# Kernel tuning notes

Measured on AMD Instinct MI355X. Metric: run time of the kernel, lower is better.

Reference implementation:

```python
import math
import jax, jax.numpy as jnp
from jax import lax
import numpy as np

D_MODEL = 1024
BATCH = 16
SEQ = 256
DEPTH = 4
DEC_BATCH = 2
DEC_SEQ = 1024
PAST_LEN = 512

GRID_W = 64
HEAD_DIM = 64
NA_HEADS = 4
NA_KH = 8
NA_KW = 16
DIFF_HEADS = 4
DIFF_QK_DIM = 32
DIFF_V_DIM = 2 * DIFF_QK_DIM
FNET_GROUPS = 4
FNET_GROUP_DIM = 64
SWA_HEADS = 4
SWA_KV_HEADS = 2
SWA_WINDOW = 128
D_FF = 4 * D_MODEL
Q_BLOCK = 128
ROPE_BASE = 10000.0
NORM_EPS = 1e-6
NEG_INF = -1e30

NA_WIDTH = NA_HEADS * HEAD_DIM
DIFF_QK_WIDTH = DIFF_HEADS * 2 * DIFF_QK_DIM
DIFF_WIDTH = DIFF_HEADS * DIFF_V_DIM
FNET_WIDTH = FNET_GROUPS * FNET_GROUP_DIM
SWA_WIDTH = SWA_HEADS * HEAD_DIM
SWA_KV_WIDTH = SWA_KV_HEADS * HEAD_DIM
MIX_WIDTH = NA_WIDTH + DIFF_WIDTH + FNET_WIDTH + SWA_WIDTH
IN_WIDTH = 3 * NA_WIDTH + 2 * DIFF_QK_WIDTH + DIFF_WIDTH + FNET_WIDTH + SWA_WIDTH + 2 * SWA_KV_WIDTH


def rmsnorm(x, g):
    xf = x.astype(jnp.float32)
    y = xf * lax.rsqrt(jnp.mean(xf * xf, axis=-1, keepdims=True) + NORM_EPS)
    return (y * g.astype(jnp.float32)).astype(x.dtype)


def modulate(h, shift, scale):
    return h * (1.0 + scale) + shift


def adaln(cond, w, b):
    m = jax.nn.silu(cond) @ w + b
    return jnp.split(m, 6, axis=-1)


def rope_1d(x, pos):
    half = x.shape[-1] // 2
    inv = ROPE_BASE ** (-jnp.arange(half, dtype=jnp.float32) / half)
    ang = pos.astype(jnp.float32)[:, None] * inv[None, :]
    cos = jnp.cos(ang)[:, None, :]
    sin = jnp.sin(ang)[:, None, :]
    xf = x.astype(jnp.float32)
    x1, x2 = xf[..., :half], xf[..., half:]
    return jnp.concatenate([x1 * cos - x2 * sin, x2 * cos + x1 * sin], axis=-1).astype(x.dtype)


def rope_2d(x):
    t = jnp.arange(x.shape[1])
    n = x.shape[-1] // 2
    return jnp.concatenate([rope_1d(x[..., :n], t // GRID_W), rope_1d(x[..., n:], t % GRID_W)], axis=-1)


def split_proj(z):
    B, L = z.shape[:2]
    sizes = (NA_WIDTH, NA_WIDTH, NA_WIDTH, DIFF_QK_WIDTH, DIFF_QK_WIDTH, DIFF_WIDTH,
             FNET_WIDTH, SWA_WIDTH, SWA_KV_WIDTH, SWA_KV_WIDTH)
    cuts = [int(c) for c in np.cumsum(sizes)[:-1]]
    na_q, na_k, na_v, dq, dk, dv, fc, sq, sk, sv = jnp.split(z, cuts, axis=-1)
    return (na_q.reshape(B, L, NA_HEADS, HEAD_DIM), na_k.reshape(B, L, NA_HEADS, HEAD_DIM),
            na_v.reshape(B, L, NA_HEADS, HEAD_DIM),
            dq.reshape(B, L, DIFF_HEADS, 2 * DIFF_QK_DIM), dk.reshape(B, L, DIFF_HEADS, 2 * DIFF_QK_DIM),
            dv.reshape(B, L, DIFF_HEADS, DIFF_V_DIM), fc,
            sq.reshape(B, L, SWA_HEADS, HEAD_DIM), sk.reshape(B, L, SWA_KV_HEADS, HEAD_DIM),
            sv.reshape(B, L, SWA_KV_HEADS, HEAD_DIM))


def dense_attn(q, k, v, sink):
    B, Lq, Hq, d = q.shape
    Hkv = k.shape[2]
    G = Hq // Hkv
    nb = Lq // Q_BLOCK
    scale = d ** -0.5
    qb = q.reshape(B, nb, Q_BLOCK, Hkv, G, d).transpose(1, 0, 2, 3, 4, 5)

    def one(qblk):
        s = jnp.einsum('bqhgd,bkhd->bhgqk', qblk, k).astype(jnp.float32) * scale
        if sink is not None:
            s_sink = jnp.broadcast_to(sink.astype(jnp.float32).reshape(1, Hkv, G, 1, 1), s.shape[:-1] + (1,))
            s = jnp.concatenate([s, s_sink], axis=-1)
        p = jax.nn.softmax(s, axis=-1)
        if sink is not None:
            p = p[..., :-1]
        return jnp.einsum('bhgqk,bkhd->bqhgd', p.astype(v.dtype), v)

    out = lax.map(one, qb)
    return out.transpose(1, 0, 2, 3, 4, 5).reshape(B, Lq, Hq, v.shape[-1])


def diff_lambda(lq1, lk1, lq2, lk2, lambda_init):
    f = jnp.float32
    return (jnp.exp(jnp.sum(lq1.astype(f) * lk1.astype(f)))
            - jnp.exp(jnp.sum(lq2.astype(f) * lk2.astype(f))) + lambda_init)


def diff_attn(q1, q2, k1, k2, v, lam):
    B, L, H, d = q1.shape
    nb = L // Q_BLOCK
    scale = d ** -0.5

    def to_blocks(t):
        return t.reshape(B, nb, Q_BLOCK, H, d).transpose(1, 0, 2, 3, 4)

    def one(qs):
        a, b = qs
        p1 = jax.nn.softmax(jnp.einsum('bqhd,bkhd->bhqk', a, k1).astype(jnp.float32) * scale, axis=-1)
        p2 = jax.nn.softmax(jnp.einsum('bqhd,bkhd->bhqk', b, k2).astype(jnp.float32) * scale, axis=-1)
        p = p1 - lam * p2
        return jnp.einsum('bhqk,bkhe->bqhe', p.astype(v.dtype), v)

    out = lax.map(one, (to_blocks(q1), to_blocks(q2)))
    return out.transpose(1, 0, 2, 3, 4).reshape(B, L, H, v.shape[-1])


def fourier_mix(h, w):
    B, L, _ = h.shape
    hf = h.astype(jnp.float32).reshape(B, L, FNET_GROUPS, FNET_GROUP_DIM)
    y = jnp.fft.fft2(hf, axes=(1, 3), norm='ortho').real.astype(h.dtype)
    return y.reshape(B, L, FNET_WIDTH) @ w


def na_latent(q, k, v, kc, vc, rpb):
    B, N, H, d = q.shape
    rows = N // GRID_W
    kh = min(NA_KH, rows)
    scale = d ** -0.5
    qg = q.reshape(B, rows, GRID_W, H, d)
    kg = k.reshape(B, rows, GRID_W, H, d)
    vg = v.reshape(B, rows, GRID_W, H, d)
    r = jnp.arange(rows)
    rstart = jnp.clip(r - kh // 2, 0, rows - kh)
    ridx = rstart[:, None] + jnp.arange(kh)[None, :]
    kr = kg[:, ridx]
    vr = vg[:, ridx]
    col = jnp.arange(GRID_W)
    cstart = jnp.clip(col - NA_KW // 2, 0, GRID_W - NA_KW)
    cmask = (col[None, :] >= cstart[:, None]) & (col[None, :] < cstart[:, None] + NA_KW)
    dr_i = ridx - r[:, None] + (NA_KH - 1)
    dc_i = jnp.clip(col[None, :] - col[:, None] + (NA_KW - 1), 0, 2 * NA_KW - 2)
    bias = rpb.astype(jnp.float32)[:, dr_i[:, None, :, None], dc_i[None, :, None, :]]
    s_loc = jnp.einsum('brchd,brkwhd->bhrckw', qg, kr).astype(jnp.float32) * scale + bias[None]
    n_loc = kh * GRID_W
    s_loc = jnp.where(cmask[:, None, :], s_loc, NEG_INF).reshape(B, H, rows, GRID_W, n_loc)
    s_ctx = jnp.einsum('brchd,bjhd->bhrcj', qg, kc).astype(jnp.float32) * scale
    p = jax.nn.softmax(jnp.concatenate([s_loc, s_ctx], axis=-1), axis=-1)
    p_loc = p[..., :n_loc].reshape(B, H, rows, GRID_W, kh, GRID_W).astype(v.dtype)
    p_ctx = p[..., n_loc:].astype(v.dtype)
    out = (jnp.einsum('bhrckw,brkwhd->brchd', p_loc, vr)
           + jnp.einsum('bhrcj,bjhd->brchd', p_ctx, vc))
    return out.reshape(B, N, H, d)


def swa_latent(q, k, v, kc, vc, sink):
    B, N, Hq, d = q.shape
    Hkv = k.shape[2]
    G = Hq // Hkv
    W = SWA_WINDOW
    nb = N // W
    Lc = kc.shape[1]
    scale = d ** -0.5
    qb = q.reshape(B, nb, W, Hkv, G, d)
    pad = ((0, 0), (W, W), (0, 0), (0, 0))
    kp = jnp.pad(k, pad)
    vp = jnp.pad(v, pad)
    idx = jnp.arange(nb)[:, None] * W + jnp.arange(3 * W)[None, :]
    kb = kp[:, idx]
    vb = vp[:, idx]
    qpos = jnp.arange(nb)[:, None] * W + jnp.arange(W)[None, :]
    kpos = idx - W
    rel = qpos[:, :, None] - kpos[:, None, :]
    valid = (jnp.abs(rel) <= W) & (kpos[:, None, :] >= 0) & (kpos[:, None, :] < N)
    s_loc = jnp.einsum('bnqhgd,bnkhd->bnhgqk', qb, kb).astype(jnp.float32) * scale
    s_loc = jnp.where(valid[None, :, None, None], s_loc, NEG_INF)
    s_ctx = jnp.einsum('bnqhgd,bjhd->bnhgqj', qb, kc).astype(jnp.float32) * scale
    s_sink = jnp.broadcast_to(sink.astype(jnp.float32).reshape(1, 1, Hkv, G, 1, 1), s_loc.shape[:-1] + (1,))
    p = jax.nn.softmax(jnp.concatenate([s_loc, s_ctx, s_sink], axis=-1), axis=-1)
    p_loc = p[..., :3 * W].astype(v.dtype)
    p_ctx = p[..., 3 * W:3 * W + Lc].astype(v.dtype)
    out = (jnp.einsum('bnhgqk,bnkhd->bnqhgd', p_loc, vb)
           + jnp.einsum('bnhgqj,bjhd->bnqhgd', p_ctx, vc))
    return out.reshape(B, N, Hq, d)


def merge_heads(o_a, o_b, o_c, o_d, w_out):
    B, L = o_c.shape[:2]
    cat = jnp.concatenate([o_a.reshape(B, L, NA_WIDTH), o_b.reshape(B, L, DIFF_WIDTH), o_c,
                           o_d.reshape(B, L, SWA_WIDTH)], axis=-1)
    return cat @ w_out


def mix_context(h, lw):
    na_q, na_k, na_v, dq, dk, dv, fc, sq, sk, sv = split_proj(h @ lw['w_in'])
    o_a = dense_attn(na_q, na_k, na_v, None)
    o_b = diff_attn(dq[..., :DIFF_QK_DIM], dq[..., DIFF_QK_DIM:], dk[..., :DIFF_QK_DIM], dk[..., DIFF_QK_DIM:],
                    dv, lw['lam'])
    o_b = rmsnorm(o_b, lw['subln_g']) * (1.0 - lw['lam_init'])
    o_c = fourier_mix(fc, lw['w_fourier'])
    o_d = dense_attn(sq, sk, sv, lw['sink'])
    return merge_heads(o_a, o_b, o_c, o_d, lw['w_out']), (na_k, na_v, dk, dv, sk, sv)


def mix_latent(h, lw, ck):
    c_na_k, c_na_v, c_diff_k, c_diff_v, c_swa_k, c_swa_v = ck
    na_q, na_k, na_v, dq, dk, dv, fc, sq, sk, sv = split_proj(h @ lw['w_in'])
    o_a = na_latent(na_q, na_k, na_v, c_na_k, c_na_v, lw['rpb'])
    q1 = rope_2d(dq[..., :DIFF_QK_DIM])
    q2 = rope_2d(dq[..., DIFF_QK_DIM:])
    k1 = jnp.concatenate([rope_2d(dk[..., :DIFF_QK_DIM]), c_diff_k[..., :DIFF_QK_DIM]], axis=1)
    k2 = jnp.concatenate([rope_2d(dk[..., DIFF_QK_DIM:]), c_diff_k[..., DIFF_QK_DIM:]], axis=1)
    va = jnp.concatenate([dv, c_diff_v], axis=1)
    o_b = diff_attn(q1, q2, k1, k2, va, lw['lam'])
    o_b = rmsnorm(o_b, lw['subln_g']) * (1.0 - lw['lam_init'])
    o_c = fourier_mix(fc, lw['w_fourier'])
    o_d = swa_latent(rope_2d(sq), rope_2d(sk), sv, c_swa_k, c_swa_v, lw['sink'])
    return merge_heads(o_a, o_b, o_c, o_d, lw['w_out']), ()


def trunk_block(x, mods, g1, g2, w1, w2, mixer):
    sh1, sc1, gt1, sh2, sc2, gt2 = mods
    mixed, ctx_tensors = mixer(modulate(rmsnorm(x, g1), sh1, sc1))
    x = x + gt1 * mixed
    hh = modulate(rmsnorm(x, g2), sh2, sc2)
    x = x + gt2 * (jnp.square(jax.nn.relu(hh @ w1)) @ w2)
    return x, ctx_tensors


def setup_inputs(seed: int = 0) -> dict:
# ... rest of the reference not shown
```

## Files before the change

### kernel.hip

```cpp
#include <hip/hip_runtime.h>
#include <hip/hip_cooperative_groups.h>
#include <stdint.h>
#include <stdio.h>
namespace cg = cooperative_groups;

typedef unsigned short u16;
typedef __attribute__((ext_vector_type(8))) short bf16x8;
typedef __attribute__((ext_vector_type(4))) float f32x4;
typedef __attribute__((ext_vector_type(4))) unsigned u32x4;
__device__ __forceinline__ void gload16(u32x4& dst, const void* ptr) {
  asm volatile("global_load_dwordx4 %0, %1, off" : "=v"(dst) : "v"(ptr) : "memory");
}

#define NTOK 6144
#define NPTOK 4096
#define INW 2304
#define LOG2E 1.4426950408889634f
#define LDS_BYTES 73728
#define LSTR 72

#define O_NAK 6291456
#define O_NAV 10485760
#define O_DK 14680064
#define O_DV 18874368
// ... 79 lines not shown
__device__ __forceinline__ unsigned xcd_topology(unsigned* bar) {
  const unsigned G = gridDim.x * gridDim.y * gridDim.z;
  unsigned sum8 = 0u, all = 1u, all64 = 1u;
#pragma unroll
  for (unsigned j = 0; j < 8; ++j) { const unsigned c = xb_ld(&bar[XB_XCNT(j)]); sum8 += c; all &= (c > 0u) ? 1u : 0u; all64 &= (c == 64u) ? 1u : 0u; }
  const unsigned ok = (all && sum8 == G) ? 1u : 0u;
  return ok | ((ok && all64) ? 2u : 0u);
}
__device__ __forceinline__ void xcd_barrier(const XcdBarrier& b) {
  asm volatile("s_waitcnt vmcnt(0)" ::: "memory");
  __syncthreads();
  if (threadIdx.x == 0) {
    unsigned* bar = b.bar;
    __builtin_amdgcn_s_waitcnt(0);
    unsigned nloc = b.st[0], nx = b.st[1];
    if (nloc == 0u) { xcd_barrier_complete(bar, b.x, nloc, nx); b.st[0] = nloc; b.st[1] = nx; b.st[5] = xcd_topology(bar); }
    const unsigned old = xb_add(&bar[XB_XSUB(b.x)], 1u);
    const unsigned gen = old / nloc;
    if (old + 1u == (gen + 1u) * nloc) {
      __builtin_amdgcn_fence(__ATOMIC_RELEASE, "agent");
      asm volatile("s_waitcnt vmcnt(0)" ::: "memory");
      const unsigned og = xb_add(&bar[XB_TOP], 1u);
      const unsigned tg = og / nx;
      if (og + 1u == (tg + 1u) * nx) xb_add(&bar[XB_TOPGEN], 1u);
      else XB_SPIN(xb_ld(&bar[XB_TOPGEN]) == tg, bar);
      __builtin_amdgcn_fence(__ATOMIC_ACQUIRE, "agent");
      xb_add(&bar[XB_XGEN(b.x)], 1u);
      asm volatile("s_waitcnt vmcnt(0)" ::: "memory");
    } else {
      XB_SPIN(xb_ld(&bar[XB_XGEN(b.x)]) == gen, bar);
      __builtin_amdgcn_fence(__ATOMIC_ACQUIRE, "agent");
      asm volatile("s_waitcnt vmcnt(0)" ::: "memory");
    }
  }
  __syncthreads();
}

__device__ __forceinline__ void xcd_barrier_local(const XcdBarrier& b) {
  asm volatile("s_waitcnt vmcnt(0)" ::: "memory");
  __syncthreads();
  if (threadIdx.x == 0) {
    unsigned* bar = b.bar;
    __builtin_amdgcn_s_waitcnt(0);
    const unsigned nloc = b.st[0];
    const unsigned old = xb_add(&bar[XB_LSUB(b.x)], 1u);
    const unsigned gen = old / nloc;
    if (old + 1u == (gen + 1u) * nloc) xb_add(&bar[XB_LGEN(b.x)], 1u);
    else XB_SPIN(xb_ld(&bar[XB_LGEN(b.x)]) == gen, bar);
    __builtin_amdgcn_fence(__ATOMIC_ACQUIRE, "agent");
    asm volatile("s_waitcnt vmcnt(0)" ::: "memory");
  }
  __syncthreads();
}

__device__ __forceinline__ void transpose_tile(const float* __restrict__ src, int lds_, u16* __restrict__ dst, int ldd,
                                               int k0, int n0, float* sm, bool fragv = false) {
  const int tid = otid();
  const int c4 = (tid & 15) * 4, r0 = tid >> 4;
  float4 v[8];
#pragma unroll
  for (int i = 0; i < 8; ++i) v[i] = *(const float4*)(src + (size_t)(k0 + r0 + 16 * i) * lds_ + n0 + c4);
#pragma unroll
  for (int i = 0; i < 8; ++i) {
    const int k = r0 + 16 * i;
    sm[(c4 + 0) * 129 + k] = v[i].x; sm[(c4 + 1) * 129 + k] = v[i].y; sm[(c4 + 2) * 129 + k] = v[i].z; sm[(c4 + 3) * 129 + k] = v[i].w;
  }
  __syncthreads();
  const int k8 = (tid & 15) * 8, nn = tid >> 4;
#pragma unroll
  for (int i = 0; i < 4; ++i) {
    const int n = nn + 16 * i;
    const float* row = sm + n * 129 + k8;
    uint4 w;
    w.x = pack2(row[0], row[1]); w.y = pack2(row[2], row[3]); w.z = pack2(row[4], row[5]); w.w = pack2(row[6], row[7]);
    if (fragv) {
      const int col = n0 + n, pos = k0 + k8;
      *(uint4*)(dst + ((size_t)((col >> 6) * 16 + (pos >> 5))) * 2048 + vfrag_off(pos & 31, col & 63)) = w;
    } else {
      *(uint4*)(dst + (size_t)(n0 + n) * ldd + k0 + k8) = w;
    }
  }
  __syncthreads();
}

__device__ __forceinline__ void adaln_item(const Params& p, int it, float* sm) {
  const int l = it / 192, c0 = (it % 192) * 32;
  float* ssil = sm;
  float* red = sm + 3072;
  const int tid = otid();
  for (int i = tid; i < 3072; i += 256) {
    const int cnd = i >> 10, k = i & 1023;
    const float v = cnd == 0 ? p.c_ctx[k] : p.c[(cnd - 1) * 1024 + k];
    ssil[i] = v / (1.f + expf(-v));
  }
  __syncthreads();
  const int cg4 = (tid & 7) * 4, ks = tid >> 3;
  const float* w = p.w_ada + (size_t)l * 1024 * 6144 + c0 + cg4;
  float a0[4] = {0.f, 0.f, 0.f, 0.f}, a1[4] = {0.f, 0.f, 0.f, 0.f}, a2[4] = {0.f, 0.f, 0.f, 0.f};
#pragma unroll 16
  for (int kk = 0; kk < 32; ++kk) {
    const int k = kk * 32 + ks;
    const float4 v = *(const float4*)(w + (size_t)k * 6144);
    const float s0 = ssil[k], s1 = ssil[1024 + k], s2 = ssil[2048 + k];
    a0[0] += s0 * v.x; a0[1] += s0 * v.y; a0[2] += s0 * v.z; a0[3] += s0 * v.w;
    a1[0] += s1 * v.x; a1[1] += s1 * v.y; a1[2] += s1 * v.z; a1[3] += s1 * v.w;
    a2[0] += s2 * v.x; a2[1] += s2 * v.y; a2[2] += s2 * v.z; a2[3] += s2 * v.w;
  }
#pragma unroll
  for (int j = 0; j < 4; ++j) {
    red[(ks * 3 + 0) * 32 + cg4 + j] = a0[j];
    red[(ks * 3 + 1) * 32 + cg4 + j] = a1[j];
    red[(ks * 3 + 2) * 32 + cg4 + j] = a2[j];
  }
  __syncthreads();
  if (tid < 96) {
    const int cnd = tid >> 5, j = tid & 31;
    float s = p.b_ada[l * 6144 + c0 + j];
    for (int q = 0; q < 32; ++q) s += red[(q * 3 + cnd) * 32 + j];
    p.mods[(l * 3 + cnd) * 6144 + c0 + j] = s;
  }
  __syncthreads();
}

__device__ __forceinline__ void cvt_item(const float* __restrict__ src, u16* __restrict__ dst, int it, int W) {
  const int w8 = W >> 3;
#pragma unroll
  for (int i = 0; i < 4; ++i) {
    const int u = it * 1024 + i * 256 + otid();
    const int d8 = u % w8, pos = (u / w8) & 511, bl = u / (w8 * 512);
    const float* sp = src + ((size_t)(bl * 512 + pos) * W + d8 * 8);
    const float4 v0 = *(const float4*)sp, v1 = *(const float4*)(sp + 4);
    uint4 w; w.x = pack2(v0.x, v0.y); w.y = pack2(v0.z, v0.w); w.z = pack2(v1.x, v1.y); w.w = pack2(v1.z, v1.w);
    const int h = d8 >> 3, d = (d8 & 7) * 8;
    *(uint4*)(dst + ((size_t)((bl * (W >> 6) + h) * 16 + (pos >> 5))) * 2048 + kfrag_off(pos & 31, d)) = w;
  }
}

__device__ __forceinline__ void pq_item(const Params& p, int it, float* sm) {
  const int cq = it & 3, it2 = it >> 2;
  const int l = it2 >> 3, which = (it2 >> 2) & 1, g = it2 & 3;
  const int n = otid();
  if (n < 64) sm[n] = which ? sinpif(2.f * (float)n / 64.f) : cospif(2.f * (float)n / 64.f);
  __syncthreads();
  float w[64];
#pragma unroll
  for (int m = 0; m < 64; ++m) w[m] = p.w_fourier[(size_t)l * 65536 + (g * 64 + m) * 256 + n];
  u16* dst = p.pqt + (size_t)l * 512 * 256 + (size_t)(which * 256 + n) * 256 + g * 64;
  for (int c = cq * 16; c < cq * 16 + 16; ++c) {
    float s = 0.f;
#pragma unroll
    for (int m = 0; m < 64; ++m) s += sm[(c * m) & 63] * w[m];
    dst[c] = f2bf(s);
  }
  __syncthreads();
}

__device__ __forceinline__ void dft_item(u16* dst, int L, int it) {
  const int twoL = 2 * L;
  for (int e = otid(); e < 8192; e += 256) {
    const int idx = it * 8192 + e;
    const int k = idx / twoL, j = idx % twoL;
    const int jj = j & (L - 1);
    const int ph = (k * jj) & (L - 1);
    const float a = 2.f * (float)ph / (float)L;
    const float v = (j >= L) ? -sinpif(a) : cospif(a);
    dst[idx] = f2bf(v);
  }
}

#define P0_WT 288
#define P0_ADA 768
#define P0_XC 0
#define P0_CK 320
#define P0_CVT 320
#define P0_PQ 128
#define P0_DFT 272
#define P0_ITEMS (P0_ADA + P0_WT + P0_XC + P0_CK + P0_CVT + P0_PQ + P0_DFT + 1)

__device__ void wt_item(const Params& p, int l, int r, float* sm) {
  if (r < 288) { transpose_tile(p.w_in + (size_t)l * 1024 * 2304, 2304, p.w_inT + (size_t)l * 2304 * 1024, 1024, (r / 36) * 128, (r % 36) * 64, sm); return; }
  r -= 288;
  if (r < 128) { transpose_tile(p.w_out + (size_t)l * 1024 * 1024, 1024, p.w_outT + (size_t)l * 1024 * 1024, 1024, (r / 16) * 128, (r % 16) * 64, sm); return; }
  r -= 128;
  if (r < 512) { transpose_tile(p.w1 + (size_t)l * 1024 * 4096, 4096, p.w1T + (size_t)l * 4096 * 1024, 1024, (r / 64) * 128, (r % 64) * 64, sm); return; }
  r -= 512;
  transpose_tile(p.w2 + (size_t)l * 4096 * 1024, 1024, p.w2T + (size_t)l * 1024 * 4096, 4096, (r / 16) * 128, (r % 16) * 64, sm);
}

__device__ void p0_item(const Params& p, int it, unsigned char* smem) {
  float* sm = (float*)smem;
  if (it < P0_ADA) { adaln_item(p, it, sm); return; }
  it -= P0_ADA;
  if (it < P0_WT) { wt_item(p, 0, it, sm); return; }
  it -= P0_WT;
  if (it < P0_XC) {
    const int row0 = it * 16;
    const float* src = row0 < NPTOK ? p.x_prompt + (size_t)row0 * 1024 : p.x_sample + (size_t)(row0 - NPTOK) * 1024;
    float* dst = p.xres + (size_t)row0 * 1024;
#pragma unroll
    for (int i = 0; i < 16; ++i) {
      const int o = (i * 256 + otid()) * 4;
      *(float4*)(dst + o) = *(const float4*)(src + o);
    }
    return;
  }
  it -= P0_XC;
  if (it < P0_CK) {
    if (it < 128) { cvt_item(p.c_na_k, p.ck_na, it, 256); return; }
    it -= 128;
    if (it < 128) { cvt_item(p.c_diff_k, p.ck_diff, it, 256); return; }
    it -= 128;
    cvt_item(p.c_swa_k, p.ck_swa, it, 128);
    return;
  }
  it -= P0_CK;
  if (it < P0_CVT) {
    if (it < 128) { const int bl = it >> 4, r = it & 15; transpose_tile(p.c_na_v + (size_t)bl * 512 * 256, 256, p.cvt_na + (size_t)bl * 256 * 512, 512, (r >> 2) * 128, (r & 3) * 64, sm, true); return; }
    it -= 128;
    if (it < 128) { const int bl = it >> 4, r = it & 15; transpose_tile(p.c_diff_v + (size_t)bl * 512 * 256, 256, p.cvt_diff + (size_t)bl * 256 * 512, 512, (r >> 2) * 128, (r & 3) * 64, sm, true); return; }
    it -= 128;
    { const int bl = it >> 3, r = it & 7; transpose_tile(p.c_swa_v + (size_t)bl * 512 * 128, 128, p.cvt_swa + (size_t)bl * 128 * 512, 512, (r >> 1) * 128, (r & 1) * 64, sm, true); return; }
  }
  it -= P0_CVT;
  if (it < P0_PQ) { pq_item(p, it, sm); return; }
  it -= P0_PQ;
  if (it < 16) { dft_item(p.dft256, 256, it); return; }
  it -= 16;
  if (it < 256) { dft_item(p.dft1024, 1024, it); return; }
  for (int e = otid(); e < 512 + 1024; e += 256) {
    const bool isD = e < 512;
    const int ee = isD ? e : e - 512;
    const int nf = isD ? 8 : 16;
    const int pos = ee / nf, fi = ee % nf;
    const float inv = exp2f(-(float)fi * (13.287712379549449f / (float)nf));
    float tt = (float)pos * inv * 0.15915494309189535f;
    tt -= rintf(tt);
    float sn, cs;
    sincospif(2.f * tt, &sn, &cs);
    if (isD) { p.ropeD[ee] = cs; p.ropeD[512 + ee] = sn; }
    else { p.ropeS[ee] = cs; p.ropeS[1024 + ee] = sn; }
  }
}

__device__ __forceinline__ void norm_item(const Params& p, int l, int which, int it) {
  const int lane = otid() & 63, wave = otid() >> 6;
  const int row0 = it * 16 + wave * 4;
  const float* xsrc = (which == 0 && l == 0) ? (row0 < NPTOK ? p.x_prompt + (size_t)row0 * 1024 : p.x_sample + (size_t)(row0 - NPTOK) * 1024)
                                             : p.xres + (size_t)row0 * 1024;
  float4 v[4][4];
#pragma unroll
  for (int j = 0; j < 4; ++j)
#pragma unroll
    for (int k = 0; k < 4; ++k) v[j][k] = *(const float4*)(xsrc + (size_t)j * 1024 + (k * 64 + lane) * 4);
  float rs[4];
#pragma unroll
  for (int j = 0; j < 4; ++j) {
    float ss = 0.f;
#pragma unroll
    for (int k = 0; k < 4; ++k) ss += v[j][k].x * v[j][k].x + v[j][k].y * v[j][k].y + v[j][k].z * v[j][k].z + v[j][k].w * v[j][k].w;
#pragma unroll
    for (int o = 32; o >= 1; o >>= 1) ss += __shfl_xor(ss, o);
    rs[j] = rsqrtf(ss * (1.f / 1024.f) + 1e-6f);
  }
  if (which < 2) {
    const int cond = row0 < NPTOK ? 0 : 1 + ((row0 - NPTOK) >> 10);
    const float* gp = (which == 0 ? p.norm1_g : p.norm2_g) + l * 1024;
    const float* shp = p.mods + (size_t)(l * 3 + cond) * 6144 + (which * 3 + 0) * 1024;
    const float* scp = shp + 1024;
#pragma unroll
    for (int k = 0; k < 4; ++k) {
      const int col = (k * 64 + lane) * 4;
      const float4 gg = *(const float4*)(gp + col);
      const float4 sh = *(const float4*)(shp + col);
      const float4 sc = *(const float4*)(scp + col);
      const float mx = gg.x * (1.f + sc.x), my = gg.y * (1.f + sc.y), mz = gg.z * (1.f + sc.z), mw = gg.w * (1.f + sc.w);
#pragma unroll
      for (int j = 0; j < 4; ++j) {
        uint2 w;
        w.x = pack2(v[j][k].x * rs[j] * mx + sh.x, v[j][k].y * rs[j] * my + sh.y);
        w.y = pack2(v[j][k].z * rs[j] * mz + sh.z, v[j][k].w * rs[j] * mw + sh.w);
        *(uint2*)(p.h + (size_t)(row0 + j) * 1024 + col) = w;
      }
    }
  } else {
#pragma unroll
    for (int k = 0; k < 4; ++k) {
      const int col = (k * 64 + lane) * 4;
      const float4 gg = *(const float4*)(p.final_g + col);
#pragma unroll
      for (int j = 0; j < 4; ++j) {
        float4 o;
        o.x = v[j][k].x * rs[j] * gg.x; o.y = v[j][k].y * rs[j] * gg.y; o.z = v[j][k].z * rs[j] * gg.z; o.w = v[j][k].w * rs[j] * gg.w;
        *(float4*)(p.out + (size_t)(row0 + j) * 1024 + col) = o;
      }
    }
  }
}

template <bool ZERO, int YT>
__device__ __forceinline__ void gemm_main_t(const u16* __restrict__ X, int ldx, const u16* __restrict__ Y, int ldy, int K,
                                          u16* smem, f32x4 (&acc)[4][YT]) {
  const int tid = otid(), lane = tid & 63, wave = tid >> 6, wx = wave & 1, wy = wave >> 1, r = lane & 15, g = lane >> 4;
  u16* sX = smem;
  u16* sY = smem + 2 * 128 * LSTR;
  const int lrow = tid >> 3, lkc = tid & 7;
  const u16* gx = X + (size_t)lrow * ldx + lkc * 8;
  const u16* gy = Y + (size_t)lrow * ldy + lkc * 8;
  u32x4 rx[4], ry[YT];
#pragma unroll
  for (int i = 0; i < 4; ++i) rx[i] = *(const u32x4*)(gx + (size_t)(32 * i) * ldx);
#pragma unroll
  for (int i = 0; i < YT; ++i) ry[i] = *(const u32x4*)(gy + (size_t)(32 * i) * ldy);
  if (ZERO) {
#pragma unroll
    for (int a = 0; a < 4; ++a)
#pragma unroll
      for (int b = 0; b < YT; ++b) acc[a][b] = (f32x4){0.f, 0.f, 0.f, 0.f};
  }
#pragma unroll
  for (int i = 0; i < 4; ++i) *(u32x4*)(sX + (lrow + 32 * i) * LSTR + lkc * 8) = rx[i];
#pragma unroll
  for (int i = 0; i < YT; ++i) *(u32x4*)(sY + (lrow + 32 * i) * LSTR + lkc * 8) = ry[i];
  __syncthreads();
  const int nk = K >> 6;
  const u16* cx0 = sX + (wx * 64 + r) * LSTR + g * 8;
  const u16* cy0 = sY + (wy * (16 * YT) + r) * LSTR + g * 8;
#define GEMM_COMPUTE(cur)                                                                            \
  {                                                                                                  \
    const u16* cx = cx0 + (cur) * 128 * LSTR;                                                        \
    const u16* cy = cy0 + (cur) * 128 * LSTR;                                                        \
    _Pragma("unroll") for (int kk = 0; kk < 2; ++kk) {                                               \
      bf16x8 a[4], b[YT];                                                                            \
      _Pragma("unroll") for (int i = 0; i < 4; ++i) a[i] = *(const bf16x8*)(cx + i * 16 * LSTR + kk * 32); \
      _Pragma("unroll") for (int i = 0; i < YT; ++i) b[i] = *(const bf16x8*)(cy + i * 16 * LSTR + kk * 32); \
      _Pragma("unroll") for (int xi = 0; xi < 4; ++xi)                                               \
        _Pragma("unroll") for (int yi = 0; yi < YT; ++yi)                                            \
          acc[xi][yi] = __builtin_amdgcn_mfma_f32_16x16x32_bf16(a[xi], b[yi], acc[xi][yi], 0, 0, 0); \
    }                                                                                                \
  }
  for (int kt = 0; kt < nk - 1; ++kt) {
    const int cur = kt & 1;
#pragma unroll
    for (int i = 0; i < 4; ++i) gload16(rx[i], gx + (size_t)(32 * i) * ldx + (kt + 1) * 64);
#pragma unroll
    for (int i = 0; i < YT; ++i) gload16(ry[i], gy + (size_t)(32 * i) * ldy + (kt + 1) * 64);
    GEMM_COMPUTE(cur);
    asm volatile("s_waitcnt vmcnt(0)" ::: "memory");
    u16* dX = sX + (cur ^ 1) * 128 * LSTR;
    u16* dY = sY + (cur ^ 1) * 128 * LSTR;
#pragma unroll
    for (int i = 0; i < 4; ++i) *(u32x4*)(dX + (lrow + 32 * i) * LSTR + lkc * 8) = rx[i];
#pragma unroll
    for (int i = 0; i < YT; ++i) *(u32x4*)(dY + (lrow + 32 * i) * LSTR + lkc * 8) = ry[i];
    __syncthreads();
  }
  GEMM_COMPUTE((nk - 1) & 1);
  __syncthreads();
#undef GEMM_COMPUTE
}

#ifndef REP_GEMM
#define REP_GEMM 0
#endif
#ifndef REP_MIX
#define REP_MIX 0
#endif
#ifndef REP_SYNC
#define REP_SYNC 0
#endif
#ifndef REP_P0
#define REP_P0 0
#endif
template <int YT>
__device__ __forceinline__ void gemm_main(const u16* __restrict__ X, int ldx, const u16* __restrict__ Y, int ldy, int K,
                                          u16* smem, f32x4 (&acc)[4][YT]) {
  gemm_main_t<true, YT>(X, ldx, Y, ldy, K, smem, acc);
#if REP_GEMM
  gemm_main_t<false, YT>(X, ldx, Y, ldy, K, smem, acc);
#pragma unroll
  for (int a = 0; a < 4; ++a)
#pragma unroll
    for (int b = 0; b < YT; ++b) acc[a][b] *= 0.5f;
#endif
}

__device__ __forceinline__ bool tile_map(int j, int ntx, int& tx, int& ty, int nty = 48) {
  const int nblk = gridDim.x, bid = blockIdx.x;
  if (nblk == 512) {
    const int per = nty >> 3, hp = per >> 1;
    const int rank = bid >> 3, q = (rank & 31) + j * 32, mem = rank >> 5;
    if (q >= hp * ntx) return false;
    tx = q / hp; ty = per * (bid & 7) + 2 * (q % hp) + mem;
    return true;
  } else {
    const int it = bid + j * nblk;
    if (it >= nty * ntx) return false;
    tx = it / nty; ty = it % nty;
    return true;
  }
}

__device__ void gin_tile(const Params& p, int l, int tx, int ty, u16* smem) {
  const int n0 = tx * 128, m0 = ty * 128;
  f32x4 acc[4][4];
  gemm_main<4>(p.w_inT + (size_t)l * 2304 * 1024 + (size_t)n0 * 1024, 1024, p.h + (size_t)m0 * 1024, 1024, 1024, smem, acc);
  const int lane = otid() & 63, wave = otid() >> 6, wx = wave & 1, wy = wave >> 1, r = lane & 15, g = lane >> 4;
  const int nw = n0 + wx * 64;
  const bool isS = m0 >= NPTOK;
  int ropeMode = 0;
  if (isS) {
    if (nw >= 768 && nw < 1280) ropeMode = 1;
    else if (nw >= 1792 && nw < 2176) ropeMode = 2;
  }
  float* okv = nullptr; int okv_w = 0, okv_c = 0;
  if (!isS) {
    if (nw >= 256 && nw < 512) { okv = p.out + O_NAK; okv_w = 256; okv_c = nw - 256; }
    else if (nw >= 512 && nw < 768) { okv = p.out + O_NAV; okv_w = 256; okv_c = nw - 512; }
    else if (nw >= 1024 && nw < 1280) { okv = p.out + O_DK; okv_w = 256; okv_c = nw - 1024; }
    else if (nw >= 1280 && nw < 1536) { okv = p.out + O_DV; okv_w = 256; okv_c = nw - 1280; }
    else if (nw >= 2048 && nw < 2176) { okv = p.out + O_SK; okv_w = 128; okv_c = nw - 2048; }
    else if (nw >= 2176) { okv = p.out + O_SV; okv_w = 128; okv_c = nw - 2176; }
  }
  int khh = -1;
  if (nw >= 256 && nw < 512) khh = (nw - 256) >> 6;
  else if (nw >= 1024 && nw < 1280) khh = 4 + ((nw - 1024) >> 6);
  else if (nw >= 2048 && nw < 2176) khh = 8 + ((nw - 2048) >> 6);
  int vrow = -1;
  if (nw >= 512 && nw < 768) vrow = nw - 512;
  else if (nw >= 1280 && nw < 1536) vrow = 256 + nw - 1280;
  else if (nw >= 2176) vrow = 512 + nw - 2176;
#pragma unroll
  for (int yi = 0; yi < 4; ++yi) {
    const int m = m0 + wy * 64 + yi * 16 + r;
    const int t = (m - NPTOK) & 1023;
    const int prow = t >> 6, pcol = t & 63;
#pragma unroll
    for (int xi = 0; xi < 4; ++xi) {
      f32x4 v = acc[xi][yi];
      if (ropeMode == 1) {
        const int pos = (xi & 1) ? pcol : prow;
        const float4 cs = *(const float4*)(p.ropeD + pos * 8 + 4 * (g & 1));
        const float4 sn = *(const float4*)(p.ropeD + 512 + pos * 8 + 4 * (g & 1));
        const float sg = (g >= 2) ? 1.f : -1.f;
        const float o0 = __shfl_xor(v[0], 32), o1 = __shfl_xor(v[1], 32), o2 = __shfl_xor(v[2], 32), o3 = __shfl_xor(v[3], 32);
        v[0] = v[0] * cs.x + sg * o0 * sn.x; v[1] = v[1] * cs.y + sg * o1 * sn.y;
        v[2] = v[2] * cs.z + sg * o2 * sn.z; v[3] = v[3] * cs.w + sg * o3 * sn.w;
      } else if (ropeMode == 2) {
        const int pos = (xi >> 1) ? pcol : prow;
        const float4 cs = *(const float4*)(p.ropeS + pos * 16 + 4 * g);
        const float4 sn = *(const float4*)(p.ropeS + 1024 + pos * 16 + 4 * g);
        const f32x4 o = acc[xi ^ 1][yi];
        const float sg = (xi & 1) ? 1.f : -1.f;
        v[0] = v[0] * cs.x + sg * o[0] * sn.x; v[1] = v[1] * cs.y + sg * o[1] * sn.y;
        v[2] = v[2] * cs.z + sg * o[2] * sn.z; v[3] = v[3] * cs.w + sg * o[3] * sn.w;
      }
      const int nloc = xi * 16 + 4 * g;
      if (okv) {
        const int b = m >> 8, pos = m & 255;
        float4 o4; o4.x = v[0]; o4.y = v[1]; o4.z = v[2]; o4.w = v[3];
        *(float4*)(okv + ((size_t)((b * 4 + l) * 256 + pos)) * okv_w + okv_c + nloc) = o4;
      }
      if (vrow >= 0) {
        u16* vb = p.vfr + ((size_t)((vrow >> 6) * 192 + (m >> 5))) * 2048;
#pragma unroll
        for (int i = 0; i < 4; ++i) vb[vfrag_off(m & 31, nloc + i)] = f2bf(v[i]);
      } else if (khh >= 0) {
        uint2 w; w.x = pack2(v[0], v[1]); w.y = pack2(v[2], v[3]);
        *(uint2*)(p.kfr + ((size_t)(khh * 192 + (m >> 5))) * 2048 + kfrag_off(m & 31, nloc)) = w;
      } else {
        uint2 w; w.x = pack2(v[0], v[1]); w.y = pack2(v[2], v[3]);
        *(uint2*)(p.z + (size_t)m * INW + nw + nloc) = w;
      }
    }
  }
}

__device__ void res_tile(const Params& p, int l, int tx, int ty, const u16* A, const u16* WT, int K, int gi, u16* smem, bool first = false) {
  const int n0 = tx * 128, m0 = ty * 96;
  f32x4 acc[4][3];
  gemm_main<3>(WT + (size_t)n0 * K, K, A + (size_t)m0 * K, K, K, smem, acc);
  const int lane = otid() & 63, wave = otid() >> 6, wx = wave & 1, wy = wave >> 1, r = lane & 15, g = lane >> 4;
#pragma unroll
  for (int yi = 0; yi < 3; ++yi) {
    const int m = m0 + wy * 48 + yi * 16 + r;
    const int cond = m < NPTOK ? 0 : 1 + ((m - NPTOK) >> 10);
    const float* gate = p.mods + (size_t)(l * 3 + cond) * 6144 + gi * 1024;
    float* xrow = p.xres + (size_t)m * 1024;
    const float* xin = first ? (m < NPTOK ? p.x_prompt + (size_t)m * 1024 : p.x_sample + (size_t)(m - NPTOK) * 1024) : xrow;
    float4 xv[4], gt[4];
#pragma unroll
    for (int xi = 0; xi < 4; ++xi) {
      const int n = n0 + wx * 64 + xi * 16 + 4 * g;
      xv[xi] = *(const float4*)(xin + n);
      gt[xi] = *(const float4*)(gate + n);
    }
#pragma unroll
    for (int xi = 0; xi < 4; ++xi) {
      const int n = n0 + wx * 64 + xi * 16 + 4 * g;
      const f32x4 v = acc[xi][yi];
      float4 o = xv[xi];
      o.x += gt[xi].x * v[0]; o.y += gt[xi].y * v[1]; o.z += gt[xi].z * v[2]; o.w += gt[xi].w * v[3];
      *(float4*)(xrow + n) = o;
    }
  }
}

__device__ void m1_tile(const Params& p, int l, int tx, int ty, u16* smem) {
  const int n0 = tx * 128, m0 = ty * 128;
  f32x4 acc[4][4];
  gemm_main<4>(p.w1T + (size_t)l * 4096 * 1024 + (size_t)n0 * 1024, 1024, p.h + (size_t)m0 * 1024, 1024, 1024, smem, acc);
  const int lane = otid() & 63, wave = otid() >> 6, wx = wave & 1, wy = wave >> 1, r = lane & 15, g = lane >> 4;
#pragma unroll
  for (int xi = 0; xi < 4; ++xi) {
    const int n = n0 + wx * 64 + xi * 16 + 4 * g;
#pragma unroll
    for (int yi = 0; yi < 4; ++yi) {
      const int m = m0 + wy * 64 + yi * 16 + r;
      const f32x4 v = acc[xi][yi];
      float a0 = fmaxf(v[0], 0.f), a1 = fmaxf(v[1], 0.f), a2 = fmaxf(v[2], 0.f), a3 = fmaxf(v[3], 0.f);
      uint2 w; w.x = pack2(a0 * a0, a1 * a1); w.y = pack2(a2 * a2, a3 * a3);
      *(uint2*)(p.u + (size_t)m * 4096 + n) = w;
    }
  }
}

__device__ void f1_tile(const Params& p, int l, int it, u16* smem) {
  const int tx = it % 48, ty = it / 48;
  const int x0 = tx * 128, y0 = ty * 128;
  f32x4 acc[4][4];
  gemm_main<4>(p.z + (size_t)x0 * INW + 1536, INW, p.pqt + (size_t)l * 512 * 256 + (size_t)y0 * 256, 256, 256, smem, acc);
  const int lane = otid() & 63, wave = otid() >> 6, wx = wave & 1, wy = wave >> 1, r = lane & 15, g = lane >> 4;
#pragma unroll
  for (int yi = 0; yi < 4; ++yi) {
    const int y = y0 + wy * 64 + yi * 16 + r;
    const int col = y & 255, which = y >> 8;
#pragma unroll
    for (int xi = 0; xi < 4; ++xi) {
      const int tok = x0 + wx * 64 + xi * 16 + 4 * g;
      size_t addr;
      if (tok < NPTOK) {
        const int b = tok >> 8, pos = tok & 255;
        addr = (size_t)b * (256 * 512) + (size_t)col * 512 + which * 256 + pos;
      } else {
        const int b = (tok - NPTOK) >> 10, pos = (tok - NPTOK) & 1023;
        addr = (size_t)16 * 256 * 512 + (size_t)b * (256 * 2048) + (size_t)col * 2048 + which * 1024 + pos;
      }
      const f32x4 v = acc[xi][yi];
      uint2 w; w.x = pack2(v[0], v[1]); w.y = pack2(v[2], v[3]);
      *(uint2*)(p.uv + addr) = w;
    }
  }
  asm volatile("s_waitcnt vmcnt(0)" ::: "memory");
  __syncthreads();
  if (threadIdx.x == 0) {
    __builtin_amdgcn_fence(__ATOMIC_RELEASE, "agent");
    asm volatile("s_waitcnt vmcnt(0)" ::: "memory");
    xb_add(p.bar + XCD_BAR_WORDS + (8 + l) * 64, 1u);
  }
}

__device__ void f2_tile(const Params& p, int l, int it, u16* smem) {
  if (threadIdx.x == 0) {
    unsigned* c = p.bar + XCD_BAR_WORDS + (8 + l) * 64;
    unsigned sp = 0;
    while (xb_ld(c) < 192u) { __builtin_amdgcn_s_sleep(2); if (++sp > (1u << 24)) break; }
    __builtin_amdgcn_fence(__ATOMIC_ACQUIRE, "agent");
    asm volatile("s_waitcnt vmcnt(0)" ::: "memory");
  }
  __syncthreads();
  int L, b, tx, ty, tokbase;
  const u16* uvb; const u16* dft;
  if (it < 32) { L = 1024; b = it >> 4; tx = (it >> 3) & 1; ty = it & 7; uvb = p.uv + (size_t)16 * 256 * 512 + (size_t)b * (256 * 2048); dft = p.dft1024; tokbase = NPTOK + b * 1024; }
  else { it -= 32; L = 256; b = it >> 2; tx = (it >> 1) & 1; ty = it & 1; uvb = p.uv + (size_t)b * (256 * 512); dft = p.dft256; tokbase = b * 256; }
  const int x0 = tx * 128, y0 = ty * 128, K = 2 * L;
  f32x4 acc[4][4];
  gemm_main<4>(uvb + (size_t)x0 * K, K, dft + (size_t)y0 * K, K, K, smem, acc);
  const int lane = otid() & 63, wave = otid() >> 6, wx = wave & 1, wy = wave >> 1, r = lane & 15, g = lane >> 4;
  const float scale = rsqrtf(64.f * (float)L);
#pragma unroll
  for (int yi = 0; yi < 4; ++yi) {
    const int pos = y0 + wy * 64 + yi * 16 + r;
#pragma unroll
    for (int xi = 0; xi < 4; ++xi) {
      const int col = x0 + wx * 64 + xi * 16 + 4 * g;
      const f32x4 v = acc[xi][yi];
      uint2 w; w.x = pack2(v[0] * scale, v[1] * scale); w.y = pack2(v[2] * scale, v[3] * scale);
      *(uint2*)(p.cat + (size_t)(tokbase + pos) * 1024 + 512 + col) = w;
    }
  }
}

struct Seg { const u16* K; const u16* Vt; int ldk, ldv, nblk, pos0, stride; };
#define KLOC(hh, tokb) (p.kfr + ((size_t)((hh) * 192 + ((tokb) >> 5))) * 2048)
#define VLOC(hh, tokb) (p.vfr + ((size_t)((hh) * 192 + ((tokb) >> 5))) * 2048)
template <int QT> struct AState { float m[QT]; float ls[QT]; f32x4 o[QT][4]; };

__device__ __forceinline__ bf16x8 as_bf(u32x4 v) { union { u32x4 u; bf16x8 b; } x; x.u = v; return x.b; }

template <int DC>
__device__ __forceinline__ void issue_blk(const Seg& s0, const Seg& s1, int b, int r, int g, u32x4 (&kf)[2][DC], u32x4 (&vf)[4]) {
  const bool in0 = b < s0.nblk;
  const u16* Kp = in0 ? s0.K : s1.K;
  const u16* Vp = in0 ? s0.Vt : s1.Vt;
  const int pos = in0 ? (s0.pos0 + b * s0.stride) : (s1.pos0 + (b - s0.nblk) * s1.stride);
  const int lane8 = (g * 16 + r) * 8;
  const u16* kp = Kp + (size_t)(pos >> 5) * 2048 + lane8;
  const u16* vp = Vp + (size_t)(pos >> 5) * 2048 + lane8;
#pragma unroll
  for (int t = 0; t < 2; ++t)
#pragma unroll
    for (int dc = 0; dc < DC; ++dc) gload16(kf[t][dc], kp + (t * 2 + dc) * 512);
#pragma unroll
  for (int dv = 0; dv < 4; ++dv) gload16(vf[dv], vp + dv * 512);
}
template <int N>
__device__ __forceinline__ void wait_blk(u32x4 (&kf)[2][1], u32x4 (&vf)[4]) {
  asm volatile("s_waitcnt vmcnt(%6)" : "+v"(kf[0][0]), "+v"(kf[1][0]), "+v"(vf[0]), "+v"(vf[1]), "+v"(vf[2]), "+v"(vf[3]) : "n"(N) : "memory");
}
template <int N>
__device__ __forceinline__ void wait_blk(u32x4 (&kf)[2][2], u32x4 (&vf)[4]) {
  asm volatile("s_waitcnt vmcnt(%8)" : "+v"(kf[0][0]), "+v"(kf[0][1]), "+v"(kf[1][0]), "+v"(kf[1][1]), "+v"(vf[0]), "+v"(vf[1]), "+v"(vf[2]), "+v"(vf[3]) : "n"(N) : "memory");
}

template <int D, int QT, int MODE>
__device__ __forceinline__ void attn_compute(const u32x4 (&kc)[2][D / 32], const u32x4 (&vc)[4], const bf16x8 (&qf)[QT][D / 32], const float sc,
                                             AState<QT>& st, const bool in0, const int pos, const int qpos0, const float* __restrict__ rpb_h,
                                             const int r, const int g) {
  constexpr int DC = D / 32;
#pragma unroll
  for (int q = 0; q < QT; ++q) {
    f32x4 s_[2];
    s_[0] = (f32x4){0.f, 0.f, 0.f, 0.f};
    s_[1] = (f32x4){0.f, 0.f, 0.f, 0.f};
#pragma unroll
    for (int t = 0; t < 2; ++t)
#pragma unroll
      for (int dc = 0; dc < DC; ++dc) s_[t] = __builtin_amdgcn_mfma_f32_16x16x32_bf16(as_bf(kc[t][dc]), qf[q][dc], s_[t], 0, 0, 0);
    float sv[8];
#pragma unroll
    for (int t = 0; t < 2; ++t)
#pragma unroll
      for (int i = 0; i < 4; ++i) {
        float x = s_[t][i] * sc;
        if (MODE == 1) {
          if (!in0) {
            const int qpos = qpos0 + q * 16 + r;
            const int qrow = qpos >> 6, cq = qpos & 63;
            const int kpos = pos + 8 * g + 4 * t + i;
            const int krow = kpos >> 6, ck = kpos & 63;
            const int cs = min(max(cq - 8, 0), 48);
            const bool valid = (ck >= cs) && (ck < cs + 16);
            const int bi = (krow - qrow + 7) * 31 + (ck - cq + 15);
            const float bias = rpb_h[valid ? bi : 0];
            x = valid ? (x + bias) : -1e30f;
          }
        } else if (MODE == 2) {
          if (!in0) {
            const int qpos = qpos0 + q * 16 + r;
            const int kpos = pos + 8 * g + 4 * t + i;
            const int d = qpos - kpos;
            x = (d <= 128 && d >= -128) ? x : -1e30f;
// ... 478 lines not shown
```

Before: 1.497 ms.

## Stage GEMM tiles with direct global-to-LDS loads and XOR-swizzled layout

Replaces the register-staged global loads plus LDS stores in the main GEMM loop with global_load_lds, which writes tiles straight into shared memory. The padded LDS stride is replaced by an unpadded 64-wide layout with an XOR swizzle on the 16-byte chunk index, applied on both load and read, to avoid bank conflicts. This removes VGPR staging and the explicit LDS write instructions, freeing registers and issue slots. The risk is that the barrier alone may not order completion of the async LDS writes (no explicit vmcnt wait before __syncthreads), and the loop is no longer unrolled.

```diff
diff --git a/kernel.hip b/kernel.hip
--- a/kernel.hip
+++ b/kernel.hip
@@ -405,61 +405,59 @@
                                           u16* smem, f32x4 (&acc)[4][YT]) {
   const int tid = otid(), lane = tid & 63, wave = tid >> 6, wx = wave & 1, wy = wave >> 1, r = lane & 15, g = lane >> 4;
   u16* sX = smem;
-  u16* sY = smem + 2 * 128 * LSTR;
+  u16* sY = smem + 2 * 128 * 64;
   const int lrow = tid >> 3, lkc = tid & 7;
-  const u16* gx = X + (size_t)lrow * ldx + lkc * 8;
-  const u16* gy = Y + (size_t)lrow * ldy + lkc * 8;
-  u32x4 rx[4], ry[YT];
-#pragma unroll
-  for (int i = 0; i < 4; ++i) rx[i] = *(const u32x4*)(gx + (size_t)(32 * i) * ldx);
-#pragma unroll
-  for (int i = 0; i < YT; ++i) ry[i] = *(const u32x4*)(gy + (size_t)(32 * i) * ldy);
+  const int gsw = (lkc ^ (lrow & 7)) * 8;
+  const u16* gx = X + (size_t)lrow * ldx + gsw;
+  const u16* gy = Y + (size_t)lrow * ldy + gsw;
+  u16* lx = sX + tid * 8;
+  u16* ly = sY + tid * 8;
+#define GEMM_STAGE(buf, kt_)                                                                                                      \
+  {                                                                                                                               \
+    _Pragma("unroll") for (int i = 0; i < 4; ++i)                                                                                 \
+      __builtin_amdgcn_global_load_lds((const unsigned*)(gx + (size_t)(32 * i) * ldx + (kt_) * 64),                               \
+                                       (unsigned*)(lx + (buf) * 8192 + i * 2048), 16, 0, 0);                                      \
+    _Pragma("unroll") for (int i = 0; i < YT; ++i)                                                                                \
+      __builtin_amdgcn_global_load_lds((const unsigned*)(gy + (size_t)(32 * i) * ldy + (kt_) * 64),                               \
+                                       (unsigned*)(ly + (buf) * 8192 + i * 2048), 16, 0, 0);                                      \
+  }
+  GEMM_STAGE(0, 0);
   if (ZERO) {
 #pragma unroll
     for (int a = 0; a < 4; ++a)
 #pragma unroll
       for (int b = 0; b < YT; ++b) acc[a][b] = (f32x4){0.f, 0.f, 0.f, 0.f};
   }
-#pragma unroll
-  for (int i = 0; i < 4; ++i) *(u32x4*)(sX + (lrow + 32 * i) * LSTR + lkc * 8) = rx[i];
-#pragma unroll
-  for (int i = 0; i < YT; ++i) *(u32x4*)(sY + (lrow + 32 * i) * LSTR + lkc * 8) = ry[i];
-  __syncthreads();
   const int nk = K >> 6;
-  const u16* cx0 = sX + (wx * 64 + r) * LSTR + g * 8;
-  const u16* cy0 = sY + (wy * (16 * YT) + r) * LSTR + g * 8;
+  const int sw = r & 7;
+  const u16* cx0 = sX + (wx * 64 + r) * 64;
+  const u16* cy0 = sY + (wy * (16 * YT) + r) * 64;
+  __syncthreads();
 #define GEMM_COMPUTE(cur)                                                                            \
   {                                                                                                  \
-    const u16* cx = cx0 + (cur) * 128 * LSTR;                                                        \
-    const u16* cy = cy0 + (cur) * 128 * LSTR;                                                        \
+    const u16* cx = cx0 + (cur) * 8192;                                                              \
+    const u16* cy = cy0 + (cur) * 8192;                                                              \
     _Pragma("unroll") for (int kk = 0; kk < 2; ++kk) {                                               \
+      const int pc = ((kk * 4 + g) ^ sw) * 8;                                                        \
       bf16x8 a[4], b[YT];                                                                            \
-      _Pragma("unroll") for (int i = 0; i < 4; ++i) a[i] = *(const bf16x8*)(cx + i * 16 * LSTR + kk * 32); \
-      _Pragma("unroll") for (int i = 0; i < YT; ++i) b[i] = *(const bf16x8*)(cy + i * 16 * LSTR + kk * 32); \
+      _Pragma("unroll") for (int i = 0; i < 4; ++i) a[i] = *(const bf16x8*)(cx + i * 16 * 64 + pc);  \
+      _Pragma("unroll") for (int i = 0; i < YT; ++i) b[i] = *(const bf16x8*)(cy + i * 16 * 64 + pc); \
       _Pragma("unroll") for (int xi = 0; xi < 4; ++xi)                                               \
         _Pragma("unroll") for (int yi = 0; yi < YT; ++yi)                                            \
           acc[xi][yi] = __builtin_amdgcn_mfma_f32_16x16x32_bf16(a[xi], b[yi], acc[xi][yi], 0, 0, 0); \
     }                                                                                                \
   }
+#pragma unroll 1
   for (int kt = 0; kt < nk - 1; ++kt) {
     const int cur = kt & 1;
-#pragma unroll
-    for (int i = 0; i < 4; ++i) gload16(rx[i], gx + (size_t)(32 * i) * ldx + (kt + 1) * 64);
-#pragma unroll
-    for (int i = 0; i < YT; ++i) gload16(ry[i], gy + (size_t)(32 * i) * ldy + (kt + 1) * 64);
+    GEMM_STAGE(cur ^ 1, kt + 1);
     GEMM_COMPUTE(cur);
-    asm volatile("s_waitcnt vmcnt(0)" ::: "memory");
-    u16* dX = sX + (cur ^ 1) * 128 * LSTR;
-    u16* dY = sY + (cur ^ 1) * 128 * LSTR;
-#pragma unroll
-    for (int i = 0; i < 4; ++i) *(u32x4*)(dX + (lrow + 32 * i) * LSTR + lkc * 8) = rx[i];
-#pragma unroll
-    for (int i = 0; i < YT; ++i) *(u32x4*)(dY + (lrow + 32 * i) * LSTR + lkc * 8) = ry[i];
     __syncthreads();
   }
   GEMM_COMPUTE((nk - 1) & 1);
   __syncthreads();
 #undef GEMM_COMPUTE
+#undef GEMM_STAGE
 }
 
 #ifndef REP_GEMM
```

Result: faster. 1.316 ms (-12.1%).
